# Kernel optimization log

Hardware: AMD Instinct MI355X
Metric: run time of the kernel (lower is better)

Reference implementation:

```python
import math
import jax, jax.numpy as jnp
from jax import lax
import numpy as np

D_MODEL = 2048
BATCH = 1
SEQ = 8192
DEPTH = 2
DEC_BATCH = 16
DEC_SEQ = 2048

PLE_DIM = 256
GRID_W = 64
QBLK = 128
N_BRANCH = 4
H_A = 4
DK_A = 64
DV_A = 128
H_B = 4
Q_RANK_B = 512
KV_RANK_B = 512
DN_B = 128
DR_B = 64
DV_B = 128
H_C = 4
KV_C = 2
DH_C = 128
H_D = 4
DH_D = 128
DILATIONS = ((128, 1), (512, 4), (2048, 16))
N_DIL = 3
BRANCH_W = 512
D_FF = 4 * D_MODEL
N_BUCKETS = 32
REL_MAX_DIST = 1024
N_BIAS_HEADS = H_A + N_DIL * H_D
ROPE_THETA = 10000.0
NORM_EPS = 1e-6
NEG_INF = -1e30
IN_SIZES = (H_A * 2 * DK_A, H_A * 2 * DK_A, H_A * DV_A,
            Q_RANK_B, KV_RANK_B, DR_B,
            H_C * DH_C, KV_C * DH_C, KV_C * DH_C,
            N_DIL * H_D * DH_D, H_D * DH_D, H_D * DH_D)
IN_SPLITS = tuple(int(s) for s in np.cumsum(IN_SIZES)[:-1])
IN_WIDTH = int(sum(IN_SIZES))


def rms_norm(x, g):
    xf = x.astype(jnp.float32)
    y = xf * lax.rsqrt(jnp.mean(xf * xf, axis=-1, keepdims=True) + NORM_EPS)
    return (y * g).astype(x.dtype)


def rel_bucket(rel):
    half = N_BUCKETS // 2
    exact = half // 2
    n = jnp.abs(rel)
    nf = jnp.maximum(n, 1).astype(jnp.float32)
    large = exact + (jnp.log(nf / exact) / math.log(REL_MAX_DIST / exact) * (half - exact)).astype(jnp.int32)
    large = jnp.minimum(large, half - 1)
    return jnp.where(rel > 0, half, 0) + jnp.where(n < exact, n, large)


def rope(x, pos):
    d = x.shape[-1]
    half = d // 2
    inv = jnp.power(ROPE_THETA, -2.0 * jnp.arange(half, dtype=jnp.float32) / d)
    ang = pos[:, None] * inv[None, :]
    cos = jnp.cos(ang)[:, None, :]
    sin = jnp.sin(ang)[:, None, :]
    x1 = x[..., :half].astype(jnp.float32)
    x2 = x[..., half:].astype(jnp.float32)
    return jnp.concatenate([x1 * cos - x2 * sin, x2 * cos + x1 * sin], axis=-1).astype(x.dtype)


def axial_rope(x, row, col):
    half = x.shape[-1] // 2
    return jnp.concatenate([rope(x[..., :half], row), rope(x[..., half:], col)], axis=-1)


def dense_attention(q, k, v, bias_tbl, scale):
    B, S, Hk, G, dk = q.shape
    T = k.shape[1]
    nb = S // QBLK
    qb = q.reshape(B, nb, QBLK, Hk, G, dk).transpose(1, 0, 2, 3, 4, 5)
    kpos = jnp.arange(T, dtype=jnp.int32)

    def one(args):
        qblk, idx = args
        s = jnp.einsum('bqhgd,bkhd->bhgqk', qblk, k, preferred_element_type=jnp.float32) * scale
        if bias_tbl is not None:
            qpos = idx * QBLK + jnp.arange(QBLK, dtype=jnp.int32)
            bucket = rel_bucket(kpos[None, :] - qpos[:, None])
            s = s + bias_tbl[bucket].transpose(2, 3, 0, 1)
        p = jax.nn.softmax(s, axis=-1)
        return jnp.einsum('bhgqk,bkhd->bqhgd', p.astype(v.dtype), v)

    o = lax.map(one, (qb, jnp.arange(nb, dtype=jnp.int32)))
    return o.transpose(1, 0, 2, 3, 4, 5).reshape(B, S, Hk, G, v.shape[-1])


def dilated_band_attention(q, k, v, window, dil, bias_tbl, scale):
    B, S, H, d = q.shape
    half = window // (2 * dil)
    L = S // dil
    nb = -(-L // half)
    Lp = nb * half

    def to_sub(x):
        return x.reshape(B, L, dil, H, x.shape[-1]).transpose(0, 2, 1, 3, 4)

    qs = jnp.pad(to_sub(q), ((0, 0), (0, 0), (0, Lp - L), (0, 0), (0, 0))).reshape(B, dil, nb, half, H, d)

    def key_blocks(x):
        xp = jnp.pad(to_sub(x), ((0, 0), (0, 0), (half, Lp - L + half), (0, 0), (0, 0)))
        xb = xp.reshape(B, dil, nb + 2, half, H, x.shape[-1])
        return jnp.concatenate([xb[:, :, :-2], xb[:, :, 1:-1], xb[:, :, 2:]], axis=3)

    kb = key_blocks(k)
    vb = key_blocks(v)
    s = jnp.einsum('brnqhd,brnkhd->brnhqk', qs, kb, preferred_element_type=jnp.float32) * scale
    qi = jnp.arange(half, dtype=jnp.int32)[:, None]
    kj = jnp.arange(3 * half, dtype=jnp.int32)[None, :]
    rel = kj - half - qi
    bias = bias_tbl[rel_bucket(rel * dil)].transpose(2, 0, 1)
    kpos = (jnp.arange(nb, dtype=jnp.int32)[:, None] - 1) * half + kj
    valid = (kpos >= 0) & (kpos < L)
    mask = (jnp.abs(rel) <= half)[None] & valid[:, None, :]
    s = jnp.where(mask[:, None], s + bias, NEG_INF)
    lse = jax.nn.logsumexp(s, axis=-1)
    p = jnp.exp(s - lse[..., None])
    o = jnp.einsum('brnhqk,brnkhd->brnqhd', p.astype(v.dtype), vb)
    o = o.reshape(B, dil, Lp, H, d)[:, :, :L].transpose(0, 2, 1, 3, 4).reshape(B, S, H, d)
    lse = lse.transpose(0, 1, 2, 4, 3).reshape(B, dil, Lp, H)[:, :, :L].transpose(0, 2, 1, 3).reshape(B, S, H)
    return o, lse


def diff_attention(aq, ak, av, q_g, k_g, lq1, lk1, lq2, lk2, out_g, bias_tbl, lam_init):
    B, S, _ = aq.shape
    q = rms_norm(aq.reshape(B, S, H_A, 2, DK_A), q_g)
    k = rms_norm(ak.reshape(B, S, H_A, 2, DK_A), k_g)
    v = av.reshape(B, S, H_A, DV_A)
    tbl = bias_tbl[:, :, None]
    o1 = dense_attention(q[:, :, :, 0, None], k[:, :, :, 0], v, tbl, DK_A ** -0.5)
    o2 = dense_attention(q[:, :, :, 1, None], k[:, :, :, 1], v, tbl, DK_A ** -0.5)
    lam = (jnp.exp(jnp.sum(lq1.astype(jnp.float32) * lk1.astype(jnp.float32)))
           - jnp.exp(jnp.sum(lq2.astype(jnp.float32) * lk2.astype(jnp.float32))) + lam_init)
    o = (o1 - lam.astype(o1.dtype) * o2)[:, :, :, 0]
    o = rms_norm(o, out_g) * (1.0 - lam_init)
    return o.reshape(B, S, H_A * DV_A)


def latent_attention(cq, ckv, kr, cq_g, ckv_g, w_uq, w_ukv, q_g, k_g, pos):
    B, S, _ = cq.shape
    q = (rms_norm(cq, cq_g) @ w_uq).reshape(B, S, H_B, DN_B + DR_B)
    kv = (rms_norm(ckv, ckv_g) @ w_ukv).reshape(B, S, H_B, DN_B + DV_B)
    k_nope = kv[..., :DN_B]
    v = kv[..., DN_B:]
    k = jnp.concatenate([k_nope, jnp.broadcast_to(kr[:, :, None, :], (B, S, H_B, DR_B))], axis=-1)
    q = rms_norm(q, q_g)
    k = rms_norm(k, k_g)
    q = jnp.concatenate([q[..., :DN_B], rope(q[..., DN_B:], pos)], axis=-1)
    k = jnp.concatenate([k[..., :DN_B], rope(k[..., DN_B:], pos)], axis=-1)
    o = dense_attention(q[:, :, :, None], k, v, None, (DN_B + DR_B) ** -0.5)
    return o.reshape(B, S, H_B * DV_B)


def axial_gqa(cq, ck, cv, q_g, k_g, row, col):
    B, S, _ = cq.shape
    q = axial_rope(rms_norm(cq.reshape(B, S, H_C, DH_C), q_g), row, col)
    k = axial_rope(rms_norm(ck.reshape(B, S, KV_C, DH_C), k_g), row, col)
    v = cv.reshape(B, S, KV_C, DH_C)
    o = dense_attention(q.reshape(B, S, KV_C, H_C // KV_C, DH_C), k, v, None, DH_C ** -0.5)
    return o.reshape(B, S, H_C * DH_C)


def dilated_mixture(dq, dk, dv, q_g, k_g, bias_tbl):
    B, S, _ = dq.shape
    q = rms_norm(dq.reshape(B, S, N_DIL, H_D, DH_D), q_g)
    k = rms_norm(dk.reshape(B, S, H_D, DH_D), k_g)
    v = dv.reshape(B, S, H_D, DH_D)
    outs = []
    lses = []
    for g, (window, dil) in enumerate(DILATIONS):
        o, l = dilated_band_attention(q[:, :, g], k, v, window, dil,
                                      bias_tbl[:, g * H_D:(g + 1) * H_D], DH_D ** -0.5)
        outs.append(o)
        lses.append(l)
    w = jax.nn.softmax(jnp.stack(lses), axis=0)
    o = jnp.einsum('gbsh,gbshd->bshd', w.astype(v.dtype), jnp.stack(outs))
    return o.reshape(B, S, H_D * DH_D)


def setup_inputs(seed: int = 0) -> dict:
    key = jax.random.key(seed)
    ks = iter(jax.random.split(key, 40))
    f32 = jnp.float32

    def nrm(shape, scale):
        return jax.random.normal(next(ks), shape, f32) * scale

    def gain(shape):
        return 1.0 + 0.1 * jax.random.normal(next(ks), shape, f32)

    return {
        'x_prompt': nrm((BATCH, SEQ, D_MODEL), 1.0),
        'x_sample': nrm((DEC_BATCH, DEC_SEQ, D_MODEL), 1.0),
        'p_prompt': nrm((DEPTH, BATCH, SEQ, PLE_DIM), 1.0),
        'p_sample': nrm((DEPTH, DEC_BATCH, DEC_SEQ, PLE_DIM), 1.0),
        'rel_bias': nrm((N_BUCKETS, N_BIAS_HEADS), 0.5),
        'norm_mix': gain((DEPTH, D_MODEL)),
        'w_in': nrm((DEPTH, D_MODEL, IN_WIDTH), D_MODEL ** -0.5),
        'a_q_norm': gain((DEPTH, DK_A)),
        'a_k_norm': gain((DEPTH, DK_A)),
        'a_lambda_q1': nrm((DEPTH, DK_A), 0.1),
        'a_lambda_k1': nrm((DEPTH, DK_A), 0.1),
        'a_lambda_q2': nrm((DEPTH, DK_A), 0.1),
        'a_lambda_k2': nrm((DEPTH, DK_A), 0.1),
        'a_out_norm': gain((DEPTH, DV_A)),
        'b_cq_norm': gain((DEPTH, Q_RANK_B)),
        'b_ckv_norm': gain((DEPTH, KV_RANK_B)),
        'b_w_uq': nrm((DEPTH, Q_RANK_B, H_B * (DN_B + DR_B)), Q_RANK_B ** -0.5),
        'b_w_ukv': nrm((DEPTH, KV_RANK_B, H_B * (DN_B + DV_B)), KV_RANK_B ** -0.5),
        'b_q_norm': gain((DEPTH, DN_B + DR_B)),
        'b_k_norm': gain((DEPTH, DN_B + DR_B)),
        'c_q_norm': gain((DEPTH, DH_C)),
        'c_k_norm': gain((DEPTH, DH_C)),
        'd_q_norm': gain((DEPTH, DH_D)),
        'd_k_norm': gain((DEPTH, DH_D)),
        'w_gate': nrm((DEPTH, N_BRANCH, D_MODEL, D_MODEL), D_MODEL ** -0.5),
        'w_branch': nrm((DEPTH, N_BRANCH, BRANCH_W, D_MODEL), BRANCH_W ** -0.5),
        'w_out': nrm((DEPTH, D_MODEL, D_MODEL), D_MODEL ** -0.5),
        'norm_ffn': gain((DEPTH, D_MODEL)),
        'w_ff1': nrm((DEPTH, D_MODEL, D_FF), D_MODEL ** -0.5),
        'w_ff2': nrm((DEPTH, D_FF, D_MODEL), D_FF ** -0.5),
        'norm_ple': gain((DEPTH, D_MODEL)),
        'w_ple_gate': nrm((DEPTH, D_MODEL, D_MODEL), D_MODEL ** -0.5),
        'w_ple_proj': nrm((DEPTH, PLE_DIM, D_MODEL), PLE_DIM ** -0.5),
    }


def reference(x_prompt, x_sample, p_prompt, p_sample, rel_bias, norm_mix, w_in,
# ... rest of the reference not shown
```

## Files before the change

### kernel.hip

```cpp
#include <hip/hip_runtime.h>
#include <hip/hip_cooperative_groups.h>
#include <cstdio>
#include <cstdint>
namespace cg = cooperative_groups;

#ifndef COOP
#define COOP 1
#endif
#ifndef ATTN_V2
#define ATTN_V2 1
#endif

#define LAS __attribute__((address_space(3)))
typedef unsigned short bf16_t;
typedef short bf16x8 __attribute__((ext_vector_type(8)));
typedef float f32x4 __attribute__((ext_vector_type(4)));
typedef float f32x16 __attribute__((ext_vector_type(16)));
typedef unsigned u32x4 __attribute__((ext_vector_type(4)));
typedef unsigned u32x2 __attribute__((ext_vector_type(2)));
typedef float f32x4u __attribute__((ext_vector_type(4), aligned(4)));

constexpr int DM = 2048, TALL = 40960, TP = 8192, SS = 2048;
constexpr int NP = 5120;
constexpr int TCM = 24576;
// ... 389 lines not shown
        f32x16 sc;
#pragma unroll
        for (int r = 0; r < 16; ++r) sc[r] = 0.f;
#pragma unroll
        for (int s = 0; s < NS; ++s) sc = __builtin_amdgcn_mfma_f32_32x32x16_bf16(kf[s], QLDS ? qst[s * 64] : qf[QLDS ? 0 : s], sc, 0, 0, 0);
        if (k0 + 32 < kend) { const bf16_t* knp = kp + (long)(k0 + 32) * ldk;
#pragma unroll
            for (int s = 0; s < NS; ++s) kf[s] = *(const bf16x8*)(knp + 16 * s); }
        if (TAB) {
#pragma unroll
            for (int r = 0; r < 16; ++r) sc[r] += tb[r >> 2][r & 3]; }
        float mx = sc[0];
#pragma unroll
        for (int r = 1; r < 16; ++r) mx = fmaxf(mx, sc[r]);
        mx = fmaxf(mx, __shfl_xor(mx, 32));
        const float mn = fmaxf(st.m, mx);
        const float alpha = __builtin_amdgcn_exp2f(st.m - mn);
        st.m = mn;
        float ps = 0.f;
#pragma unroll
        for (int r = 0; r < 16; ++r) { sc[r] = __builtin_amdgcn_exp2f(sc[r] - mn); ps += sc[r]; }
        st.l = st.l * alpha + ps;
#pragma unroll
        for (int d = 0; d < 4; ++d)
#pragma unroll
            for (int r = 0; r < 16; ++r) st.o[d][r] *= alpha;
        u32x4 p0, p1;
        p0.x = cvt_pk_bf16(sc[0], sc[1]); p0.y = cvt_pk_bf16(sc[2], sc[3]); p0.z = cvt_pk_bf16(sc[4], sc[5]); p0.w = cvt_pk_bf16(sc[6], sc[7]);
        p1.x = cvt_pk_bf16(sc[8], sc[9]); p1.y = cvt_pk_bf16(sc[10], sc[11]); p1.z = cvt_pk_bf16(sc[12], sc[13]); p1.w = cvt_pk_bf16(sc[14], sc[15]);
        const bf16x8 pf0 = __builtin_bit_cast(bf16x8, p0), pf1 = __builtin_bit_cast(bf16x8, p1);
#pragma unroll
        for (int d = 0; d < 4; ++d) { st.o[d] = __builtin_amdgcn_mfma_f32_32x32x16_bf16(vf[d][0], pf0, st.o[d], 0, 0, 0); st.o[d] = __builtin_amdgcn_mfma_f32_32x32x16_bf16(vf[d][1], pf1, st.o[d], 0, 0, 0); }
    }
}
__device__ __forceinline__ void astate_finish(AState& st) {
    const float l = st.l + __shfl_xor(st.l, 32); const float inv = 1.0f / l;
#pragma unroll
    for (int d = 0; d < 4; ++d)
#pragma unroll
        for (int r = 0; r < 16; ++r) st.o[d][r] *= inv;
}
__device__ __forceinline__ void store_o(const f32x16 (&o)[4], bf16_t* op) {
#pragma unroll
    for (int d = 0; d < 4; ++d)
#pragma unroll
        for (int g = 0; g < 4; ++g) { u32x2 w; w.x = cvt_pk_bf16(o[d][4 * g], o[d][4 * g + 1]); w.y = cvt_pk_bf16(o[d][4 * g + 2], o[d][4 * g + 3]); *(u32x2*)(op + 32 * d + 8 * g) = w; }
}
__device__ __forceinline__ int pi32(int n) { return (n & ~12) | ((n & 4) << 1) | ((n & 8) >> 1); }

struct AttnBufs { const bf16_t* PROJ; const bf16_t* VT; const bf16_t* QB; const bf16_t* KB; const bf16_t* VTB; bf16_t* BR; const float* tabA; const float* tabD; };

__device__ __forceinline__ void attn_unit(const Args& a, const AttnBufs& B, int layer, int mixer, int head, int row0  , int S, int q0  , int lane, LAS float* stash) {
#define ATT_LANE_SETUP int ln_ = lane; asm volatile("" : "+v"(ln_)); const int n = ln_ & 31, hi = ln_ >> 5, pr = pi32(n); const long qrow = (long)row0 + q0 + n; bf16_t* op = B.BR + qrow * 2048 + 4 * hi;
#ifdef ONLY_MIXER
    mixer = ONLY_MIXER;
#endif
    if (mixer == 0) {
        ATT_LANE_SETUP
        const float lam_init = layer == 0 ? 0.2f : 0.35550906759f;
        const float d1 = wave_sum(a.in[I_ALQ1][layer * 64 + lane] * a.in[I_ALK1][layer * 64 + lane]);
        const float d2 = wave_sum(a.in[I_ALQ2][layer * 64 + lane] * a.in[I_ALK2][layer * 64 + lane]);
        const float lam = expf(d1) - expf(d2) + lam_init;
        const bf16_t* vp = B.VT + (long)(head * 128 + n) * TCM + row0 + 8 * hi;
        const float* tp = B.tabA + head * TABA_N + TABA_OFF - (q0 + n) + 8 * hi;
        { AState st; astate_init(st);
          attn_pass<64, true>(st, B.PROJ + qrow * NP + PC_AQ + head * 128 + 8 * hi, B.PROJ + (long)(row0 + pr) * NP + PC_AK + head * 128 + 8 * hi, NP, vp, TCM, 0, S, tp);
          astate_finish(st);
#pragma unroll
          for (int d = 0; d < 4; ++d)
#pragma unroll
              for (int r = 0; r < 16; ++r) stash[(d * 16 + r) * 64 + lane] = st.o[d][r]; }
        AState st; astate_init(st);
        attn_pass<64, true>(st, B.PROJ + qrow * NP + PC_AQ + head * 128 + 64 + 8 * hi, B.PROJ + (long)(row0 + pr) * NP + PC_AK + head * 128 + 64 + 8 * hi, NP, vp, TCM, 0, S, tp);
        astate_finish(st);
        float ss = 0.f;
#pragma unroll
        for (int d = 0; d < 4; ++d)
#pragma unroll
            for (int r = 0; r < 16; ++r) { const float v = stash[(d * 16 + r) * 64 + lane] - lam * st.o[d][r]; st.o[d][r] = v; ss += v * v; }
        ss += __shfl_xor(ss, 32);
        const float rs = (1.0f - lam_init) / sqrtf(ss * (1.0f / 128.0f) + EPS);
        const float* gn = a.in[I_AON] + layer * 128 + 4 * hi;
#pragma unroll
        for (int d = 0; d < 4; ++d)
#pragma unroll
            for (int g = 0; g < 4; ++g) { const f32x4 gg = *(const f32x4*)(gn + 32 * d + 8 * g);
#pragma unroll
                for (int e = 0; e < 4; ++e) st.o[d][4 * g + e] *= rs * gg[e]; }
        store_o(st.o, op + head * 128);
    } else if (mixer == 1) {
        ATT_LANE_SETUP
        AState st; astate_init(st);
        attn_pass<192, false, true>(st, B.QB + qrow * 768 + head * 192 + 8 * hi, B.KB + (long)(row0 + pr) * 768 + head * 192 + 8 * hi, 768,
                              B.VTB + (long)(head * 128 + n) * TCM + row0 + 8 * hi, TCM, 0, S, nullptr, (LAS bf16x8*)stash + lane);
        astate_finish(st); store_o(st.o, op + 512 + head * 128);
    } else if (mixer == 2) {
        ATT_LANE_SETUP
        const int kv = head >> 1;
        AState st; astate_init(st);
        attn_pass<128, false>(st, B.PROJ + qrow * NP + PC_CQ + head * 128 + 8 * hi, B.PROJ + (long)(row0 + pr) * NP + PC_CK + kv * 128 + 8 * hi, NP,
                              B.VT + (long)(512 + kv * 128 + n) * TCM + row0 + 8 * hi, TCM, 0, S, nullptr);
        astate_finish(st); store_o(st.o, op + 1024 + head * 128);
    } else {
        ATT_LANE_SETUP
        AState st; astate_init(st);
        const bf16_t* kp = B.PROJ + (long)(row0 + pr) * NP + PC_DK + head * 128 + 8 * hi;
        const bf16_t* vp = B.VT + (long)(768 + head * 128 + n) * TCM + row0 + 8 * hi;
#pragma unroll 1
        for (int g = 0; g < 3; ++g) { const int W = g == 0 ? 64 : (g == 1 ? 256 : 1024);
            const int kb = q0 - W > 0 ? q0 - W : 0, ke = q0 + 32 + W < S ? q0 + 32 + W : S;
            attn_pass<128, true>(st, B.PROJ + qrow * NP + PC_DQ + (g * 4 + head) * 128 + 8 * hi, kp, NP, vp, TCM, kb, ke, B.tabD + (g * 4 + head) * TABD_N + TABD_OFF - (q0 + n) + 8 * hi); }
        astate_finish(st); store_o(st.o, op + 1536 + head * 128);
    }
}
__device__ __forceinline__ void attn_phase(const Args& a, const AttnBufs& B, int layer, int chunk, unsigned* ctr, int lane, LAS float* stash) {
    const int npr = chunk == 0 ? 1 : 0, nsm = chunk == 0 ? 4 : 12, TC = chunk == 0 ? 16384 : 24576;
    const int nP = npr * 1024, nS = nsm * 256, nD = TC / 8, total = 3 * nP + 3 * nS + nD;
    for (;;) {
        unsigned uu = 0; if (lane == 0) uu = atomicAdd(ctr, 1u);
        int u = __builtin_amdgcn_readfirstlane((int)uu);
        if (u >= total) break;
        int mixer, head, row0, S, q0;
        if (u < 3 * nP) { mixer = u / nP; const int r = u % nP; q0 = (r % 256) * 32; head = r / 256; row0 = 0; S = TP; }
        else { u -= 3 * nP;
            if (u < 3 * nS) { mixer = u / nS; const int r = u % nS; q0 = (r % 64) * 32; head = (r / 64) % 4; row0 = npr * TP + (r / 256) * SS; S = SS; }
            else { u -= 3 * nS; mixer = 3; const int qb = u % (TC / 32); head = u / (TC / 32); const int q = qb * 32;
                if (npr && q < TP) { row0 = 0; S = TP; } else { row0 = npr * TP + ((q - npr * TP) / SS) * SS; S = SS; }
                q0 = q - row0; } }
#ifdef ONLY_MIXER
        if (mixer != ONLY_MIXER) continue;
#endif
        attn_unit(a, B, layer, mixer, head, row0, S, q0, lane, stash);
    }
}


constexpr int A2_RSV = 144, A2_BUFSZ = 64 * 400 + 128 * A2_RSV;
static_assert(2 * A2_BUFSZ <= 131072 && 2 * A2_BUFSZ >= 65536, "attention LDS");
template <int DKL, int DK, bool TAB>
__device__ __forceinline__ void attn2_pass(AState& st, LAS unsigned char* buf, const bf16_t* qp, int koff, const bf16_t* Kg, long ldk, const bf16_t* Vg, long ldv,
                                           int kbeg, int kend, const float* tp, int wlo, int whi, int tid_in, int lane) {
    constexpr int NS = DK / 16, PR = DKL / 8, NKP = DKL / 64, RSK = DKL * 2 + 16, KBYTES = 64 * RSK;
    int tid = tid_in; asm volatile("" : "+v"(tid));
    const int n = lane & 31, hi = lane >> 5, pr = pi32(n);
    bf16x8 qf[NS];
#pragma unroll
    for (int s = 0; s < NS; ++s) qf[s] = *(const bf16x8*)(qp + 16 * s);
    u32x4 kreg[NKP], vreg[2];
    int krow[NKP], kc[NKP];
#pragma unroll
    for (int i = 0; i < NKP; ++i) { const int p = tid + 512 * i; krow[i] = p / PR; kc[i] = p % PR; }
#define A2_GLOAD(k0_) do { _Pragma("unroll") for (int i = 0; i < NKP; ++i) kreg[i] = *(const u32x4*)(Kg + (long)((k0_) + krow[i]) * ldk + 8 * kc[i]); \
        _Pragma("unroll") for (int i = 0; i < 2; ++i) { const int p = tid + 512 * i; vreg[i] = *(const u32x4*)(Vg + (long)(p >> 3) * ldv + (k0_) + 8 * (p & 7)); } } while (0)
#define A2_LSTORE(b_) do { _Pragma("unroll") for (int i = 0; i < NKP; ++i) *(LAS u32x4*)(buf + (b_) * A2_BUFSZ + krow[i] * RSK + kc[i] * 16) = kreg[i]; \
        _Pragma("unroll") for (int i = 0; i < 2; ++i) { const int p = tid + 512 * i; *(LAS u32x4*)(buf + (b_) * A2_BUFSZ + KBYTES + (p >> 3) * A2_RSV + (p & 7) * 16) = vreg[i]; } } while (0)
    A2_GLOAD(kbeg); A2_LSTORE(0); __syncthreads();
    int b = 0;
    const int kfo = pr * RSK + koff + hi * 16, vfo = KBYTES + n * A2_RSV + hi * 16;
    for (int k0 = kbeg; k0 < kend; k0 += 64) {
        const bool more = k0 + 64 < kend;
        if (more) A2_GLOAD(k0 + 64);
        LAS unsigned char* bb = buf + b * A2_BUFSZ;
#pragma unroll
        for (int sb = 0; sb < 2; ++sb) {
            const int ks = k0 + 32 * sb;
            if (ks + 32 <= wlo || ks >= whi) continue;
            f32x4 tb[4];
            if (TAB) {
#pragma unroll
                for (int s = 0; s < 2; ++s) { tb[2 * s] = *(const f32x4u*)(tp + ks + 16 * s); tb[2 * s + 1] = *(const f32x4u*)(tp + ks + 16 * s + 4); } }
            f32x16 sc;
#pragma unroll
            for (int r = 0; r < 16; ++r) sc[r] = 0.f;
#pragma unroll
            for (int s = 0; s < NS; ++s) { const bf16x8 kf = *(const LAS bf16x8*)(bb + kfo + (32 * sb) * RSK + 32 * s); sc = __builtin_amdgcn_mfma_f32_32x32x16_bf16(kf, qf[s], sc, 0, 0, 0); }
            if (TAB) {
#pragma unroll
                for (int r = 0; r < 16; ++r) sc[r] += tb[r >> 2][r & 3]; }
            float mx = sc[0];
#pragma unroll
            for (int r = 1; r < 16; ++r) mx = fmaxf(mx, sc[r]);
            mx = fmaxf(mx, __shfl_xor(mx, 32));
            if (__any(mx > st.m + 8.0f)) {
                const float mn = fmaxf(st.m, mx); const float alpha = __builtin_amdgcn_exp2f(st.m - mn); st.m = mn; st.l *= alpha;
#pragma unroll
                for (int d = 0; d < 4; ++d)
#pragma unroll
                    for (int r = 0; r < 16; ++r) st.o[d][r] *= alpha;
            }
            float ps = 0.f;
#pragma unroll
            for (int r = 0; r < 16; ++r) { sc[r] = __builtin_amdgcn_exp2f(sc[r] - st.m); ps += sc[r]; }
            st.l += ps;
            u32x4 p0, p1;
            p0.x = cvt_pk_bf16(sc[0], sc[1]); p0.y = cvt_pk_bf16(sc[2], sc[3]); p0.z = cvt_pk_bf16(sc[4], sc[5]); p0.w = cvt_pk_bf16(sc[6], sc[7]);
            p1.x = cvt_pk_bf16(sc[8], sc[9]); p1.y = cvt_pk_bf16(sc[10], sc[11]); p1.z = cvt_pk_bf16(sc[12], sc[13]); p1.w = cvt_pk_bf16(sc[14], sc[15]);
            const bf16x8 pf0 = __builtin_bit_cast(bf16x8, p0), pf1 = __builtin_bit_cast(bf16x8, p1);
#pragma unroll
            for (int d = 0; d < 4; ++d) {
                const bf16x8 v0 = *(const LAS bf16x8*)(bb + vfo + (32 * d) * A2_RSV + 64 * sb), v1 = *(const LAS bf16x8*)(bb + vfo + (32 * d) * A2_RSV + 64 * sb + 32);
                st.o[d] = __builtin_amdgcn_mfma_f32_32x32x16_bf16(v0, pf0, st.o[d], 0, 0, 0); st.o[d] = __builtin_amdgcn_mfma_f32_32x32x16_bf16(v1, pf1, st.o[d], 0, 0, 0); }
        }
        if (more) A2_LSTORE(b ^ 1);
        __syncthreads();
        b ^= 1;
    }
#undef A2_GLOAD
#undef A2_LSTORE
}

__device__ __forceinline__ void attn2_unit(const Args& a, const AttnBufs& B, int layer, int mixer, int head, int row0, int S, int q0, int tid, int lane, int wave, LAS unsigned char* buf) {
#ifdef ONLY_MIXER2
    mixer = ONLY_MIXER2;
#endif
    if (mixer == 0) {
        int ln_ = lane; asm volatile("" : "+v"(ln_)); const int n = ln_ & 31, hi = ln_ >> 5;
        const int half = wave >> 2, qw = q0 + 32 * (wave & 3); const long qrow = (long)row0 + qw + n;
        const float lam_init = layer == 0 ? 0.2f : 0.35550906759f;
        AState st; astate_init(st);
        attn2_pass<128, 64, true>(st, buf, B.PROJ + qrow * NP + PC_AQ + head * 128 + 64 * half + 8 * hi, 128 * half, B.PROJ + (long)row0 * NP + PC_AK + head * 128, NP,
                                  B.VT + (long)(head * 128) * TCM + row0, TCM, 0, S, B.tabA + head * TABA_N + TABA_OFF - (qw + n) + 8 * hi, 0, S, tid, ln_);
        astate_finish(st);
        LAS float* xb = (LAS float*)buf + (wave & 3) * 4096;
        if (half == 1) {
#pragma unroll
            for (int d = 0; d < 4; ++d)
#pragma unroll
                for (int r = 0; r < 16; ++r) xb[(d * 16 + r) * 64 + ln_] = st.o[d][r]; }
        __syncthreads();
        if (half == 0) {
            const float d1 = wave_sum(a.in[I_ALQ1][layer * 64 + ln_] * a.in[I_ALK1][layer * 64 + ln_]);
            const float d2 = wave_sum(a.in[I_ALQ2][layer * 64 + ln_] * a.in[I_ALK2][layer * 64 + ln_]);
            const float lam = expf(d1) - expf(d2) + lam_init;
            float ss = 0.f;
#pragma unroll
            for (int d = 0; d < 4; ++d)
#pragma unroll
                for (int r = 0; r < 16; ++r) { const float v = st.o[d][r] - lam * xb[(d * 16 + r) * 64 + ln_]; st.o[d][r] = v; ss += v * v; }
            ss += __shfl_xor(ss, 32);
            const float rs = (1.0f - lam_init) / sqrtf(ss * (1.0f / 128.0f) + EPS);
            const float* gn = a.in[I_AON] + layer * 128 + 4 * hi;
#pragma unroll
            for (int d = 0; d < 4; ++d)
#pragma unroll
                for (int g = 0; g < 4; ++g) { const f32x4 gg = *(const f32x4*)(gn + 32 * d + 8 * g);
#pragma unroll
                    for (int e = 0; e < 4; ++e) st.o[d][4 * g + e] *= rs * gg[e]; }
            store_o(st.o, B.BR + qrow * 2048 + 4 * hi + head * 128);
        }
    } else if (mixer == 1) {
        int ln_ = lane; asm volatile("" : "+v"(ln_)); const int n = ln_ & 31, hi = ln_ >> 5;
        const int qw = q0 + 32 * wave; const long qrow = (long)row0 + qw + n;
        AState st; astate_init(st);
        attn2_pass<192, 192, false>(st, buf, B.QB + qrow * 768 + head * 192 + 8 * hi, 0, B.KB + (long)row0 * 768 + head * 192, 768,
                                    B.VTB + (long)(head * 128) * TCM + row0, TCM, 0, S, nullptr, 0, S, tid, ln_);
        astate_finish(st); store_o(st.o, B.BR + qrow * 2048 + 4 * hi + 512 + head * 128);
    } else if (mixer == 2) {
        int ln_ = lane; asm volatile("" : "+v"(ln_)); const int n = ln_ & 31, hi = ln_ >> 5;
        const int qw = q0 + 32 * wave; const long qrow = (long)row0 + qw + n; const int kv = head >> 1;
        AState st; astate_init(st);
        attn2_pass<128, 128, false>(st, buf, B.PROJ + qrow * NP + PC_CQ + head * 128 + 8 * hi, 0, B.PROJ + (long)row0 * NP + PC_CK + kv * 128, NP,
                                    B.VT + (long)(512 + kv * 128) * TCM + row0, TCM, 0, S, nullptr, 0, S, tid, ln_);
        astate_finish(st); store_o(st.o, B.BR + qrow * 2048 + 4 * hi + 1024 + head * 128);
    } else {
        int ln_ = lane; asm volatile("" : "+v"(ln_)); const int n = ln_ & 31, hi = ln_ >> 5;
        const int qw = q0 + 32 * wave; const long qrow = (long)row0 + qw + n;
        AState st; astate_init(st);
#pragma unroll 1
        for (int g = 0; g < 3; ++g) { const int W = g == 0 ? 64 : (g == 1 ? 256 : 1024);
            const int kb = q0 - W > 0 ? q0 - W : 0, ke = q0 + 256 + W < S ? q0 + 256 + W : S;
            attn2_pass<128, 128, true>(st, buf, B.PROJ + qrow * NP + PC_DQ + (g * 4 + head) * 128 + 8 * hi, 0, B.PROJ + (long)row0 * NP + PC_DK + head * 128, NP,
                                       B.VT + (long)(768 + head * 128) * TCM + row0, TCM, kb, ke, B.tabD + (g * 4 + head) * TABD_N + TABD_OFF - (qw + n) + 8 * hi, qw - W, qw + 32 + W, tid, ln_); }
        astate_finish(st); store_o(st.o, B.BR + qrow * 2048 + 4 * hi + 1536 + head * 128);
    }
}
__device__ __forceinline__ void attn2_phase(const Args& a, const AttnBufs& B, int layer, int chunk, unsigned* ctr, int tid, int lane, int wave, LAS unsigned char* lds) {
    const int npr = chunk == 0 ? 1 : 0, nsm = chunk == 0 ? 4 : 12, TC = chunk == 0 ? 16384 : 24576;
    const int c0 = npr * 128, c1 = npr * 128, c2 = npr * 256, c3 = TC / 64, c4 = nsm * 32, c5 = nsm * 32, c6 = nsm * 64;
    const int total = c0 + c1 + c2 + c3 + c4 + c5 + c6;
    volatile LAS int* uw = (volatile LAS int*)(lds + 131072);
    for (;;) {
        __syncthreads();
        if (tid == 0) *uw = (int)atomicAdd(ctr, 1u);
        __syncthreads();
        int u = __builtin_amdgcn_readfirstlane(*uw);
        if (u >= total) break;
        int mixer, head, row0, S, q0;
        if (u < c0 + c1 + c2) { row0 = 0; S = TP;
            if (u < c0) { mixer = 1; q0 = (u % 32) * 256; head = u / 32; }
            else if (u < c0 + c1) { u -= c0; mixer = 2; q0 = (u % 32) * 256; head = u / 32; }
            else { u -= c0 + c1; mixer = 0; q0 = (u % 64) * 128; head = u / 64; }
        } else { u -= c0 + c1 + c2;
            if (u < c3) { mixer = 3; const int nb = TC / 256; const int q = (u % nb) * 256; head = u / nb;
                if (npr && q < TP) { row0 = 0; S = TP; } else { row0 = npr * TP + ((q - npr * TP) / SS) * SS; S = SS; }
                q0 = q - row0; }
            else { u -= c3; S = SS;
                if (u < c4) { mixer = 1; q0 = (u % 8) * 256; head = (u / 8) % 4; row0 = npr * TP + (u / 32) * SS; }
                else if (u < c4 + c5) { u -= c4; mixer = 2; q0 = (u % 8) * 256; head = (u / 8) % 4; row0 = npr * TP + (u / 32) * SS; }
                else { u -= c4 + c5; mixer = 0; q0 = (u % 16) * 128; head = (u / 16) % 4; row0 = npr * TP + (u / 64) * SS; } } }
        attn2_unit(a, B, layer, mixer, head, row0, S, q0, tid, lane, wave, lds);
    }
}

__global__ void __launch_bounds__(512, 2) mega(Args a) {
    extern __shared__ __attribute__((aligned(16))) unsigned char lds_raw[];
    LAS unsigned char* lds = (LAS unsigned char*)lds_raw;
    const int G = gridDim.x, bx = blockIdx.x;
    unsigned char* ws = a.ws;
    unsigned* ctl = (unsigned*)(ws + WS_CTL);
    float* tabA = (float*)(ws + WS_TABA); float* tabD = (float*)(ws + WS_TABD);
    unsigned char* W = ws + WS_W;
    bf16_t* H = (bf16_t*)(ws + WS_H);
    bf16_t* PROJ = (bf16_t*)(ws + WS_R1 + R1_PROJ); bf16_t* VT = (bf16_t*)(ws + WS_R1 + R1_VT); bf16_t* QB = (bf16_t*)(ws + WS_R1 + R1_QB);
    bf16_t* KB = (bf16_t*)(ws + WS_R1 + R1_KB); bf16_t* VTB = (bf16_t*)(ws + WS_R1 + R1_VTB);
    bf16_t* Y = (bf16_t*)(ws + WS_R1); bf16_t* FFH = (bf16_t*)(ws + WS_R1);
    bf16_t* BR = (bf16_t*)(ws + WS_R2); float* PART = (float*)(ws + WS_R2); bf16_t* U = (bf16_t*)(ws + WS_R2);
    bf16_t* MERGED = (bf16_t*)(ws + WS_R3); bf16_t* P16 = (bf16_t*)(ws + WS_R3);
    cg::grid_group grid = cg::this_grid();

    for (int pid = a.ph_lo; pid < a.ph_hi; ++pid) {
        int tid = threadIdx.x; asm volatile("" : "+v"(tid));
        const int lane = tid & 63, wave = __builtin_amdgcn_readfirstlane(tid >> 6);
        const int gw = bx * 8 + wave, ngw = G * 8;
        const int layer = pid / 31, q = pid % 31;
        if (q == 0) {
            if (layer == 0) build_tables(a.in[I_RELB], tabA, tabD, bx * 512 + tid, G * 512);
#ifndef NO_CONV
            convert_weights(a, layer, W, (LAS float*)(lds + wave * 16384), gw, ngw, lane);
#endif
        } else {
            const int chunk = (q - 1) / 15, k = (q - 1) % 15 + 1;
            const int m0 = chunk == 0 ? 0 : 16384, TC = chunk == 0 ? 16384 : 24576, nMt = TC / 256;
            const float* xs0 = layer == 0 ? a.in[I_XP] : a.out; const float* xs1 = layer == 0 ? a.in[I_XS] : a.out + (size_t)TP * DM;
#ifdef NO_ROWS
            if (0) {
#else
            if (k == 1 || k == 10 || k == 13) {
#endif
                if (k == 1 || k == 10) { if (k == 10) { xs0 = a.out; xs1 = a.out + (size_t)TP * DM; }
                    const float* g = (k == 1 ? a.in[I_NMIX] : a.in[I_NFFN]) + layer * DM;
                    for (int r = gw; r < TC; r += ngw) norm_row(xrow_ptr(xs0, xs1, m0 + r), g, H + (size_t)r * DM, lane);
                } else {
                    const float* g = a.in[I_NPLE] + layer * DM;
                    for (int r = gw; r < TC; r += ngw) { const int m = m0 + r; norm_row(a.out + (size_t)m * DM, g, H + (size_t)r * DM, lane);
                        const float* pr = m < TP ? a.in[I_PP] + ((size_t)layer * TP + m) * 256 : a.in[I_PS] + ((size_t)layer * 32768 + (m - TP)) * 256;
                        const f32x4 v = *(const f32x4*)(pr + 4 * lane); u32x2 w; w.x = cvt_pk_bf16(v[0], v[1]); w.y = cvt_pk_bf16(v[2], v[3]); *(u32x2*)(P16 + (size_t)r * 256 + 4 * lane) = w; }
                }
#ifdef NO_ROWS
            } else if (0) {
#else
            } else if (k == 3 || k == 5) {
#endif
                for (int r = gw; r < TC; r += ngw) { const int m = m0 + r; const int tseq = m < TP ? m : (m - TP) % SS;
                    if (k == 3) post1_row(a, layer, PROJ + (size_t)r * NP, tseq, lane);
                    else post2_row(a, layer, QB + (size_t)r * 768, KB + (size_t)r * 768, PROJ + (size_t)r * NP, tseq, lane); }
            } else if (k == 6) {
                AttnBufs B{PROJ, VT, QB, KB, VTB, BR, tabA, tabD};
#ifndef NO_ATTN
                #if ATTN_V2
                attn2_phase(a, B, layer, chunk, ctl + 64 * (layer * 2 + chunk), tid, lane, wave, lds);
#else
                attn_phase(a, B, layer, chunk, ctl + 64 * (layer * 2 + chunk), lane, (LAS float*)(lds + wave * 16384));
#endif
#endif
            } else {
                const int njobs = (k == 2) ? 2 : (k == 4 ? 3 : 1);
                int coff = 0;
                for (int j = 0; j < njobs; ++j) {
                    pg8::Gemm g; pg8::Epi E; int nM = nMt, nN = 8, rep = 1, adiv = 1 << 30; long astep = 0;
                    E.kind = pg8::EK_BF16; E.O = nullptr; E.ldc = 0; E.Y = nullptr; E.part = nullptr; E.xs0 = xs0; E.xs1 = xs1; E.xout = a.out; E.m0 = m0;
                    g.A = H; g.Bt = (const bf16_t*)(W + WO_IN); g.lda = 2048; g.ldb = 2048; g.K = 2048;
                    if (k == 2 && j == 0) { nN = NP / 256; E.O = PROJ; E.ldc = NP; }
                    else if (k == 2) { g.A = (const bf16_t*)(W + WO_INV); g.Bt = H; nM = NVT / 256; nN = nMt; E.O = VT; E.ldc = TCM; }
                    else if (k == 4 && j == 0) { g.A = PROJ + PC_BCQ; g.lda = NP; g.Bt = (const bf16_t*)(W + WO_UQ); g.ldb = 512; g.K = 512; nN = 3; E.O = QB; E.ldc = 768; }
                    else if (k == 4 && j == 1) { g.A = PROJ + PC_BCKV; g.lda = NP; g.Bt = (const bf16_t*)(W + WO_UKN); g.ldb = 512; g.K = 512; nN = 2; E.kind = pg8::EK_SPLIT192; E.O = KB; E.ldc = 768; }
                    else if (k == 4) { g.A = (const bf16_t*)(W + WO_UKV); g.lda = 512; g.Bt = PROJ + PC_BCKV; g.ldb = NP; g.K = 512; nM = 2; nN = nMt; E.O = VTB; E.ldc = TCM; }
                    else if (k == 7) { g.A = BR; g.Bt = (const bf16_t*)(W + WO_B); g.ldb = 512; g.K = 512; nN = 32; adiv = 8; astep = 1024; E.O = Y; E.ldc = 8192; }
                    else if (k == 8) { g.Bt = (const bf16_t*)(W + WO_G); nN = 32; E.kind = pg8::EK_GATE; E.O = MERGED; E.Y = Y; }
                    else if (k == 9) { g.A = MERGED; g.Bt = (const bf16_t*)(W + WO_O); E.kind = pg8::EK_RES; }
                    else if (k == 11) { g.Bt = (const bf16_t*)(W + WO_1); nN = 32; E.kind = pg8::EK_RELU2; E.O = FFH; E.ldc = 8192; }
                    else if (k == 12) { g.A = FFH; g.lda = 8192; g.Bt = (const bf16_t*)(W + WO_2); g.ldb = 8192; g.K = 8192; E.kind = pg8::EK_RES; E.xs0 = a.out; E.xs1 = a.out + (size_t)TP * DM; }
                    else if (k == 14) { g.A = P16; g.lda = 256; g.Bt = (const bf16_t*)(W + WO_PP); g.ldb = 256; g.K = 256; E.O = U; E.ldc = 2048; }
                    else { g.Bt = (const bf16_t*)(W + WO_PG); E.kind = pg8::EK_PLE; E.Y = U; E.xs0 = a.out; E.xs1 = a.out + (size_t)TP * DM; }
                    pg8::Order S; S.init(nM, nN, G, (bx + G - coff) % G, rep, adiv, astep);
#ifndef NO_GEMM
                    pg8::gemm_phase<true>(lds, g, S, E, tid);
#endif
                    coff = (coff + (nM * nN) % G) % G;
                }
            }
        }
        if (pid + 1 < a.ph_hi) grid.sync();
    }
}

extern "C" void kernel_launch(void* const* d_in, const int* in_sizes, int n_in, void* d_out, int out_size, void* d_ws, size_t ws_size, hipStream_t stream) {
    static int grid = 0;
    if (grid == 0) {
        if (n_in != 33 || out_size != TALL * DM || ws_size < WS_END) { fprintf(stderr, "kernel_launch: unexpected shapes (n_in %d out %d ws %zu need %zu)\n", n_in, out_size, ws_size, (size_t)WS_END); grid = -1; return; }
        int dev = 0, cus = 0, per_cu = 0;
        hipGetDevice(&dev); hipDeviceGetAttribute(&cus, hipDeviceAttributeMultiprocessorCount, dev);
        if (hipFuncSetAttribute((const void*)mega, hipFuncAttributeMaxDynamicSharedMemorySize, LDS_BYTES) != hipSuccess) { fprintf(stderr, "kernel_launch: hipFuncSetAttribute failed\n"); grid = -1; return; }
        if (hipOccupancyMaxActiveBlocksPerMultiprocessor(&per_cu, (const void*)mega, 512, LDS_BYTES) != hipSuccess || per_cu < 1) per_cu = 1;
        (void)hipGetLastError();
        grid = cus * per_cu;
        if (grid <= 0) grid = 256;
    }
    if (grid < 0) return;
    hipMemsetAsync((char*)d_ws + WS_CTL, 0, 4096, stream);
    Args a{};
    for (int i = 0; i < 33; ++i) a.in[i] = (const float*)d_in[i];
    a.out = (float*)d_out; a.ws = (unsigned char*)d_ws;
    constexpr int NPH = 62;
#if COOP
    a.ph_lo = 0; a.ph_hi = NPH;
    void* args[] = {&a};
    hipError_t e = hipLaunchCooperativeKernel((const void*)mega, dim3(grid), dim3(512), args, LDS_BYTES, stream);
    if (e != hipSuccess) fprintf(stderr, "cooperative launch failed: %s (grid %d)\n", hipGetErrorString(e), grid);
#else
    for (int p = 0; p < NPH; ++p) { a.ph_lo = p; a.ph_hi = p + 1; hipLaunchKernelGGL(mega, dim3(grid), dim3(512), LDS_BYTES, stream, a); }
#endif
}
```

Measured before the change: 17.69 ms.

## Replace cooperative grid.sync with hierarchical per-XCD atomic barrier

Adds a two-level grid barrier. Blocks first arrive on a per-XCD counter, then the last block of each XCD arrives on a top-level counter, and waiters spin with sleep on generation words. It replaces cg grid.sync for every phase after the first, with the first sync left in place so all per-XCD arrival counts are posted. The goal is lower barrier latency across the roughly 61 phase boundaries by cutting contention on a single global counter. In exchange it adds a timeout escape that could break synchronisation, relies on LDS scratch at a fixed offset, and enlarges the control memset.

```diff
diff --git a/kernel.hip b/kernel.hip
--- a/kernel.hip
+++ b/kernel.hip
@@ -715,6 +715,68 @@
     }
 }
 
+
+#define XB_TMO      128
+#define XB_XCNT(j)  (256  + 64 * (j))
+#define XB_XSUB(j)  (1280 + 64 * (j))
+#define XB_XGEN(j)  (2304 + 64 * (j))
+#define XB_TOP      3328
+#define XB_TOPGEN   3392
+#define XCD_BAR_WORDS 3456
+#define XB_SPIN_CAP (1u << 22)
+__device__ __forceinline__ unsigned xb_ld(unsigned* p)              { return __hip_atomic_load(p, __ATOMIC_RELAXED, __HIP_MEMORY_SCOPE_AGENT); }
+__device__ __forceinline__ unsigned xb_add(unsigned* p, unsigned v) { return __hip_atomic_fetch_add(p, v, __ATOMIC_RELAXED, __HIP_MEMORY_SCOPE_AGENT); }
+__device__ __forceinline__ unsigned xb_xcc_id() { return (unsigned)__builtin_amdgcn_s_getreg((3 << 11) | 20) & 0xFu; }
+#define XB_SPIN(cond, bar) do { unsigned _sp = 0; while (cond) { __builtin_amdgcn_s_sleep(1); \
+    if ((++_sp & 255u) == 0u) { if (xb_ld(&(bar)[XB_TMO])) break; if (_sp > XB_SPIN_CAP) { atomicAdd(&(bar)[XB_TMO], 1u); break; } } } } while (0)
+struct XcdBarrier { unsigned* bar; unsigned x; volatile LAS unsigned* st; };
+__device__ __forceinline__ XcdBarrier xcd_barrier_post(unsigned* bar, volatile LAS unsigned* st) {
+    XcdBarrier b; b.bar = bar; b.x = xb_xcc_id(); b.st = st;
+    if (threadIdx.x == 0) (void)xb_add(&bar[XB_XCNT(b.x)], 1u);
+    return b;
+}
+__device__ __forceinline__ void xcd_barrier_complete(unsigned* bar, unsigned x, unsigned& nloc, unsigned& nx) {
+    const unsigned G = gridDim.x * gridDim.y * gridDim.z;
+    unsigned sum, cnt, mine, sp = 0u;
+    for (;;) {
+        sum = 0u; cnt = 0u; mine = 0u;
+#pragma unroll
+        for (unsigned j = 0; j < 16; ++j) { const unsigned c = xb_ld(&bar[XB_XCNT(j)]); sum += c; cnt += (c > 0u) ? 1u : 0u; mine = (j == x) ? c : mine; }
+        if (sum == G) break;
+        __builtin_amdgcn_s_sleep(1);
+        if ((++sp & 255u) == 0u) { if (xb_ld(&bar[XB_TMO])) break; if (sp > XB_SPIN_CAP) { atomicAdd(&bar[XB_TMO], 1u); break; } }
+    }
+    nloc = mine > 0u ? mine : 1u; nx = cnt > 0u ? cnt : 1u;
+}
+__device__ __forceinline__ void xcd_barrier(const XcdBarrier& b) {
+    asm volatile("s_waitcnt vmcnt(0)" ::: "memory");
+    __syncthreads();
+    if (threadIdx.x == 0) {
+        unsigned* bar = b.bar;
+        __builtin_amdgcn_s_waitcnt(0);
+        unsigned nloc = b.st[0], nx = b.st[1];
+        if (nloc == 0u) { xcd_barrier_complete(bar, b.x, nloc, nx); b.st[0] = nloc; b.st[1] = nx; }
+        const unsigned old = xb_add(&bar[XB_XSUB(b.x)], 1u);
+        const unsigned gen = old / nloc;
+        if (old + 1u == (gen + 1u) * nloc) {
+            __builtin_amdgcn_fence(__ATOMIC_RELEASE, "agent");
+            asm volatile("s_waitcnt vmcnt(0)" ::: "memory");
+            const unsigned og = xb_add(&bar[XB_TOP], 1u);
+            const unsigned tg = og / nx;
+            if (og + 1u == (tg + 1u) * nx) xb_add(&bar[XB_TOPGEN], 1u);
+            else XB_SPIN(xb_ld(&bar[XB_TOPGEN]) == tg, bar);
+            __builtin_amdgcn_fence(__ATOMIC_ACQUIRE, "agent");
+            xb_add(&bar[XB_XGEN(b.x)], 1u);
+            asm volatile("s_waitcnt vmcnt(0)" ::: "memory");
+        } else {
+            XB_SPIN(xb_ld(&bar[XB_XGEN(b.x)]) == gen, bar);
+            __builtin_amdgcn_fence(__ATOMIC_ACQUIRE, "agent");
+            asm volatile("s_waitcnt vmcnt(0)" ::: "memory");
+        }
+    }
+    __syncthreads();
+}
+
 __global__ void __launch_bounds__(512, 2) mega(Args a) {
     extern __shared__ __attribute__((aligned(16))) unsigned char lds_raw[];
     LAS unsigned char* lds = (LAS unsigned char*)lds_raw;
@@ -730,6 +792,10 @@
     bf16_t* BR = (bf16_t*)(ws + WS_R2); float* PART = (float*)(ws + WS_R2); bf16_t* U = (bf16_t*)(ws + WS_R2);
     bf16_t* MERGED = (bf16_t*)(ws + WS_R3); bf16_t* P16 = (bf16_t*)(ws + WS_R3);
     cg::grid_group grid = cg::this_grid();
+    volatile LAS unsigned* bst = (volatile LAS unsigned*)(lds + 131072 + 64);
+    if (threadIdx.x < 2) bst[threadIdx.x] = 0u;
+    __syncthreads();
+    XcdBarrier xbar = xcd_barrier_post(ctl + 1024, bst);
 
     for (int pid = a.ph_lo; pid < a.ph_hi; ++pid) {
         int tid = threadIdx.x; asm volatile("" : "+v"(tid));
@@ -803,7 +869,7 @@
                 }
             }
         }
-        if (pid + 1 < a.ph_hi) grid.sync();
+        if (pid + 1 < a.ph_hi) { if (pid == a.ph_lo) grid.sync(); else xcd_barrier(xbar); }
     }
 }
 
@@ -820,7 +886,7 @@
         if (grid <= 0) grid = 256;
     }
     if (grid < 0) return;
-    hipMemsetAsync((char*)d_ws + WS_CTL, 0, 4096, stream);
+    hipMemsetAsync((char*)d_ws + WS_CTL, 0, 32768, stream);
     Args a{};
     for (int i = 0; i < 33; ++i) a.in[i] = (const float*)d_in[i];
     a.out = (float*)d_out; a.ws = (unsigned char*)d_ws;
```

Result: faster. 16.85 ms (-4.7%).
